# Optimization experiments

Hardware: AMD Instinct MI355X
Metric: run time of the kernel (lower is better)

Reference implementation:

```python
import math
import jax, jax.numpy as jnp
from jax import lax

D_MODEL = 1024
BATCH = 8
SEQ = 2048
DEPTH = 4
DEC_BATCH = 128
DEC_SEQ = 1
PAST_LEN = 16384

N_MIXERS = 3
LAYER_MIXER = tuple(i % N_MIXERS for i in range(DEPTH))
N_RET_LAYERS = LAYER_MIXER.count(0)
N_SSD_LAYERS = LAYER_MIXER.count(1)
N_HG_LAYERS = LAYER_MIXER.count(2)
EPS = 1e-6

RET_HEADS = D_MODEL // 256
RET_QK_DIM = D_MODEL // RET_HEADS
RET_V_DIM = 2 * RET_QK_DIM
RET_CHUNK = 128
ROPE_BASE = 10000.0

SSD_D_INNER = 2 * D_MODEL
SSD_HEAD_DIM = 64
SSD_HEADS = SSD_D_INNER // SSD_HEAD_DIM
SSD_GROUPS = 4
SSD_STATE = 128
SSD_CONV = 4
SSD_CONV_DIM = SSD_D_INNER + 2 * SSD_GROUPS * SSD_STATE
SSD_CHUNK = 128
DT_MIN = 0.001
DT_MAX = 0.1

HG_KEY_DIM = 128
HG_HEADS = D_MODEL // HG_KEY_DIM
HG_VAL_DIM = D_MODEL // HG_HEADS
HG_CHUNK = 64

D_FF = -(-8 * D_MODEL // (3 * 256)) * 256


def _rmsnorm(x, w=None):
    y = x * lax.rsqrt(jnp.mean(x * x, axis=-1, keepdims=True) + EPS)
    return y if w is None else y * w


def _rotary(x, pos):
    half = x.shape[-1] // 2
    inv = 1.0 / (ROPE_BASE ** (jnp.arange(half, dtype=jnp.float32) / half))
    ang = pos.astype(jnp.float32)[:, None] * inv[None, :]
    cos = jnp.cos(ang)[None, :, None, :]
    sin = jnp.sin(ang)[None, :, None, :]
    x1, x2 = x[..., :half], x[..., half:]
    return jnp.concatenate([x1 * cos - x2 * sin, x2 * cos + x1 * sin], axis=-1)


def _chunk_recurrence(q, k, v, log_a, h0, chunk):
    B, L = q.shape[0], q.shape[1]
    c = min(chunk, L)
    n = -(-L // c)
    pad = n * c - L

    def prep(t):
        t = t.astype(jnp.float32)
        if pad:
            t = jnp.pad(t, [(0, 0), (0, pad)] + [(0, 0)] * (t.ndim - 2))
        return jnp.moveaxis(t.reshape((B, n, c) + t.shape[2:]), 1, 0)

    qs, ks, vs, las = prep(q), prep(k), prep(v), prep(log_a)
    mask = jnp.tril(jnp.ones((c, c), dtype=bool))
    per_channel = log_a.ndim == 4

    def step(S, blk):
        qc, kc, vc, ac = blk
        cum = jnp.cumsum(ac, axis=1)
        tot = cum[:, -1]
        seg = cum[:, :, None] - cum[:, None]
        if per_channel:
            dec = jnp.exp(jnp.where(mask[None, :, :, None, None], seg, -jnp.inf))
            scores = jnp.einsum('bihk,bjhk,bijhk->bijh', qc, kc, dec)
            q_in = qc * jnp.exp(cum)
            k_out = kc * jnp.exp(tot[:, None] - cum)
            s_dec = jnp.exp(tot)[..., None]
        else:
            dec = jnp.exp(jnp.where(mask[None, :, :, None], seg, -jnp.inf))
            scores = jnp.einsum('bihk,bjhk->bijh', qc, kc) * dec
            q_in = qc * jnp.exp(cum)[..., None]
            k_out = kc * jnp.exp(tot[:, None] - cum)[..., None]
            s_dec = jnp.exp(tot)[..., None, None]
        o = jnp.einsum('bijh,bjhv->bihv', scores, vc) + jnp.einsum('bihk,bhkv->bihv', q_in, S)
        S = S * s_dec + jnp.einsum('bjhk,bjhv->bhkv', k_out, vc)
        return S, o

    S, o = lax.scan(step, h0.astype(jnp.float32), (qs, ks, vs, las))
    o = jnp.moveaxis(o, 0, 1).reshape((B, n * c) + o.shape[3:])[:, :L]
    return o, S


def _retention(h, pos, state, w_in, w_out):
    B, L, _ = h.shape
    qk = RET_HEADS * RET_QK_DIM
    vd = RET_HEADS * RET_V_DIM
    q, k, v, g = jnp.split(h @ w_in, [qk, 2 * qk, 2 * qk + vd], axis=-1)
    q = _rotary(q.reshape(B, L, RET_HEADS, RET_QK_DIM), pos)
    k = _rotary(k.reshape(B, L, RET_HEADS, RET_QK_DIM), pos) * (RET_QK_DIM ** -0.5)
    v = v.reshape(B, L, RET_HEADS, RET_V_DIM)
    log_gamma = jnp.log1p(-jnp.exp2(-5.0 - jnp.arange(RET_HEADS, dtype=jnp.float32)))
    log_a = jnp.broadcast_to(log_gamma, (B, L, RET_HEADS))
    o, new_state = _chunk_recurrence(q, k, v, log_a, state, RET_CHUNK)
    o = _rmsnorm(o).reshape(B, L, vd)
    return (jax.nn.silu(g) * o) @ w_out, new_state


def _ssd(h, state, conv_buf, w_in, conv_w, conv_b, dt_bias, a_log, d_skip, norm_w, w_out):
    B, L, _ = h.shape
    z, xbc, dt = jnp.split(h @ w_in, [SSD_D_INNER, SSD_D_INNER + SSD_CONV_DIM], axis=-1)
    xpad = jnp.concatenate([conv_buf.astype(jnp.float32), xbc], axis=1)
    conv = conv_b + sum(xpad[:, w:w + L] * conv_w[w] for w in range(SSD_CONV))
    new_buf = xpad[:, L:]
    xbc = jax.nn.silu(conv)
    gn = SSD_GROUPS * SSD_STATE
    xs, bm, cm = jnp.split(xbc, [SSD_D_INNER, SSD_D_INNER + gn], axis=-1)
    dt = jax.nn.softplus(dt + dt_bias)
    a = -jnp.exp(a_log.astype(jnp.float32))
    xs = xs.reshape(B, L, SSD_HEADS, SSD_HEAD_DIM)
    rep = SSD_HEADS // SSD_GROUPS
    bm = jnp.repeat(bm.reshape(B, L, SSD_GROUPS, SSD_STATE), rep, axis=2)
    cm = jnp.repeat(cm.reshape(B, L, SSD_GROUPS, SSD_STATE), rep, axis=2)
    y, new_state = _chunk_recurrence(cm, bm, xs * dt[..., None], dt * a, state, SSD_CHUNK)
    y = y + d_skip[:, None] * xs
    y = y.reshape(B, L, SSD_D_INNER) * jax.nn.silu(z)
    y = _rmsnorm(y.reshape(B, L, SSD_GROUPS, SSD_D_INNER // SSD_GROUPS)).reshape(B, L, SSD_D_INNER) * norm_w
    return y @ w_out, new_state, new_buf


def _hgrn2(h, state, lb, w_in, norm_w, w_out):
    B, L, _ = h.shape
    kd = HG_HEADS * HG_KEY_DIM
    vd = HG_HEADS * HG_VAL_DIM
    q, f, i, g = jnp.split(h @ w_in, [kd, 2 * kd, 2 * kd + vd], axis=-1)
    q = jax.nn.silu(q).reshape(B, L, HG_HEADS, HG_KEY_DIM) * (HG_KEY_DIM ** -0.5)
    f = lb + (1.0 - lb) * jax.nn.sigmoid(f)
    k = (1.0 - f).reshape(B, L, HG_HEADS, HG_KEY_DIM)
    log_a = jnp.log(f).reshape(B, L, HG_HEADS, HG_KEY_DIM)
    v = i.reshape(B, L, HG_HEADS, HG_VAL_DIM)
    o, new_state = _chunk_recurrence(q, k, v, log_a, state, HG_CHUNK)
    o = _rmsnorm(o, norm_w).reshape(B, L, vd) * jax.nn.silu(g)
    return o @ w_out, new_state


def _swiglu(h, w_in, w_out):
    gate, up = jnp.split(h @ w_in, 2, axis=-1)
    return (jax.nn.silu(gate) * up) @ w_out


def _trunk(x, c, pos0, h_ret, h_ssd, conv_buf, h_hg, p):
    B, L, _ = x.shape
    x = x.astype(jnp.float32)
    pos = pos0 + jnp.arange(L, dtype=jnp.int32)
    c_act = jax.nn.silu(c.astype(jnp.float32))
    lb = jnp.cumsum(jax.nn.softmax(p['hg_lb_logits'].astype(jnp.float32), axis=0), axis=0)
    lb = lb - lb[:1]
    new_ret, new_ssd, new_conv, new_hg = [], [], [], []
    for layer in range(DEPTH):
        mod = c_act @ p['w_ada'][layer] + p['b_ada'][layer]
        sh_m, sc_m, g_m, sh_f, sc_f, g_f = [m[:, None, :] for m in jnp.split(mod, 6, axis=-1)]
        h = _rmsnorm(x, p['norm_mix_pre'][layer]) * (1.0 + sc_m) + sh_m
        kind = LAYER_MIXER[layer]
        j = LAYER_MIXER[:layer].count(kind)
        if kind == 0:
            out, s = _retention(h, pos, h_ret[j], p['ret_w_in'][j], p['ret_w_out'][j])
            new_ret.append(s)
        elif kind == 1:
            out, s, buf = _ssd(h, h_ssd[j], conv_buf[j], p['ssd_w_in'][j], p['ssd_conv_w'][j],
                               p['ssd_conv_b'][j], p['ssd_dt_bias'][j], p['ssd_a_log'][j],
                               p['ssd_d'][j], p['ssd_norm'][j], p['ssd_w_out'][j])
            new_ssd.append(s)
            new_conv.append(buf)
        else:
            out, s = _hgrn2(h, h_hg[j], lb[layer], p['hg_w_in'][j], p['hg_norm'][j], p['hg_w_out'][j])
            new_hg.append(s)
        x = x + g_m * _rmsnorm(out, p['norm_mix_post'][layer])
        h = _rmsnorm(x, p['norm_ffn_pre'][layer]) * (1.0 + sc_f) + sh_f
        x = x + g_f * _rmsnorm(_swiglu(h, p['ffn_w_in'][layer], p['ffn_w_out'][layer]), p['norm_ffn_post'][layer])
    return x, jnp.stack(new_ret), jnp.stack(new_ssd), jnp.stack(new_conv), jnp.stack(new_hg)


def setup_inputs(seed: int = 0) -> dict:
    key = jax.random.key(seed)
    keys = iter(jax.random.split(key, 32))

    def nrm(shape, scale):
        return scale * jax.random.normal(next(keys), shape, jnp.float32)

    def gain(shape):
        return 1.0 + nrm(shape, 0.05)

    D = D_MODEL
    ret_in = 2 * RET_HEADS * RET_QK_DIM + 2 * RET_HEADS * RET_V_DIM
    ssd_in = 2 * SSD_D_INNER + 2 * SSD_GROUPS * SSD_STATE + SSD_HEADS
    hg_in = 2 * HG_HEADS * HG_KEY_DIM + 2 * HG_HEADS * HG_VAL_DIM
    dt = jnp.exp(jax.random.uniform(next(keys), (N_SSD_LAYERS, SSD_HEADS), jnp.float32,
                                    math.log(DT_MIN), math.log(DT_MAX)))
    a_log = jnp.log(jax.random.uniform(next(keys), (N_SSD_LAYERS, SSD_HEADS), jnp.float32, 1.0, 16.0))
    return {
        'x_prompt': nrm((BATCH, SEQ, D), 1.0),
        'x_sample': nrm((DEC_BATCH, DEC_SEQ, D), 1.0),
        'c_prompt': nrm((BATCH, D), 1.0),
        'c_sample': nrm((DEC_BATCH, D), 1.0),
        'state_ret': nrm((N_RET_LAYERS, DEC_BATCH, RET_HEADS, RET_QK_DIM, RET_V_DIM), 0.1),
        'state_ssd': nrm((N_SSD_LAYERS, DEC_BATCH, SSD_HEADS, SSD_STATE, SSD_HEAD_DIM), 0.1),
        'state_conv': nrm((N_SSD_LAYERS, DEC_BATCH, SSD_CONV - 1, SSD_CONV_DIM), 1.0),
        'state_hgrn': nrm((N_HG_LAYERS, DEC_BATCH, HG_HEADS, HG_KEY_DIM, HG_VAL_DIM), 0.3),
        'w_ada': nrm((DEPTH, D, 6 * D), 0.5 * D ** -0.5),
        'b_ada': nrm((DEPTH, 6 * D), 0.1),
        'norm_mix_pre': gain((DEPTH, D)),
        'norm_mix_post': gain((DEPTH, D)),
        'norm_ffn_pre': gain((DEPTH, D)),
        'norm_ffn_post': gain((DEPTH, D)),
        'ret_w_in': nrm((N_RET_LAYERS, D, ret_in), D ** -0.5),
        'ret_w_out': nrm((N_RET_LAYERS, RET_HEADS * RET_V_DIM, D), (RET_HEADS * RET_V_DIM) ** -0.5),
        'ssd_w_in': nrm((N_SSD_LAYERS, D, ssd_in), D ** -0.5),
        'ssd_conv_w': nrm((N_SSD_LAYERS, SSD_CONV, SSD_CONV_DIM), SSD_CONV ** -0.5),
        'ssd_conv_b': nrm((N_SSD_LAYERS, SSD_CONV_DIM), 0.02),
        'ssd_dt_bias': dt + jnp.log(-jnp.expm1(-dt)),
        'ssd_a_log': a_log,
        'ssd_d': gain((N_SSD_LAYERS, SSD_HEADS)),
        'ssd_norm': gain((N_SSD_LAYERS, SSD_D_INNER)),
        'ssd_w_out': nrm((N_SSD_LAYERS, SSD_D_INNER, D), SSD_D_INNER ** -0.5),
        'hg_w_in': nrm((N_HG_LAYERS, D, hg_in), D ** -0.5),
        'hg_lb_logits': nrm((DEPTH, HG_HEADS * HG_KEY_DIM), 1.0),
# ... rest of the reference not shown
```

## Files before the change

kernel.hip:

```cpp
#include <hip/hip_runtime.h>
#include <cstdio>
#include <cstdint>
namespace pg8 {
#define PG8_LAS __attribute__((address_space(3)))
typedef unsigned short bf16_t;
typedef short bf16x8 __attribute__((ext_vector_type(8)));
typedef float f32x4 __attribute__((ext_vector_type(4)));
typedef unsigned u32x4 __attribute__((ext_vector_type(4)));
constexpr int BM = 256, BK = 64, HALF = 128, HTB = HALF * BK * 2  , STAGE_BYTES = 8 * HTB, NXCD = 8, WGM = 8;

__host__ __device__ __forceinline__ int lds_byte(int r, int c) { const int st = (r >> 4) * 2 + (c >> 5), rr = r & 15, cc = c & 31, ob = rr * 64 + cc * 2; return st * 1024 + (ob ^ (((ob >> 9) & 1) << 5)); }
__host__ __device__ __forceinline__ void stage_rc(int b, int& R, int& C) { const int st = b / 1024, sb = b % 1024, swz = sb ^ (((sb >> 9) & 1) << 5); R = (st >> 1) * 16 + swz / 64; C = (st & 1) * 32 + (swz % 64) / 2; }
__host__ __device__ __forceinline__ int perm32(int rho) { const int n = rho >> 4, i = rho & 15; return 8 * (i >> 2) + 4 * n + (i & 3); }

struct Unit { int pm, pn; };
struct Gemm { const bf16_t* A; const bf16_t* Bt; int M, N, K; };

struct StaticOrder {
    int nM, nN, nwg, G, c;
    __host__ __device__ void init(int M, int N, int G_, int c_) { nM = M / BM; nN = N / BM; nwg = nM * nN; G = G_; c = c_; }
    __host__ __device__ bool next(int i, Unit& u) const {
        const long L = (long)i * G + c; if (L >= nwg) return false;
        int wgid = (int)L; { const int q = nwg / NXCD, r = nwg % NXCD, xcd = wgid % NXCD, off = wgid / NXCD; wgid = (xcd < r ? xcd * (q + 1) : r * (q + 1) + (xcd - r) * q) + off; }
        const int nig = WGM * nN, gid = wgid / nig, fm = gid * WGM, gsz = (nM - fm) < WGM ? (nM - fm) : WGM;
// ... 600 lines not shown
    for (int o = F.tid * 16; o < Cf::VS * Cf::RSK; o += 512 * 16) *(LAS v4u*)(F.lds + Cf::ST + o) = (v4u){0u, 0u, 0u, 0u};
}
template <class Cf> __device__ __forceinline__ void rec_store_state(Frame& F, const f32x4 (&S)[Cf::KPW][Cf::VS / 16], float* dst, int ldv) {
    const int fr = F.lane & 15, fq = F.lane >> 4;
#pragma unroll
    for (int ki = 0; ki < Cf::KPW; ++ki) { const int kt = F.wave + 8 * ki;
#pragma unroll
        for (int vt = 0; vt < Cf::VS / 16; ++vt)
#pragma unroll
            for (int r = 0; r < 4; ++r) dst[(size_t)(16 * kt + 4 * fq + r) * ldv + 16 * vt + fr] = S[ki][vt][r]; }
}

struct CfRet { static constexpr int C = 64, KD = 256, VS = 64, KPW = 2, RSK = 528, RSV = 144, RSP = 144; static constexpr bool CH = false;
    static constexpr int QA = 0, KA = 33792, QB = QA, KB = KA, V = 67584, VB = 76800, PM = 86016, ST = 95232, CUM = 129024, DS = 0, END = 129280; };
static_assert(CfRet::END <= SCR_BYTES, "ret lds");
struct RetOut { bf16* dst;
    __device__ __forceinline__ void operator()(int tok, int i, int vv0, const f32x4 o) const { *(GAS v2u*)(dst + (size_t)tok * 2048 + vv0) = pack4v(o); } };
__device__ __forceinline__ void ret_prompt_item(Frame& F, int item, const bf16* Q, const bf16* K, const bf16* V, bf16* RO, float* st_out) {
    const int b = item >> 5, h = (item >> 3) & 3, vs = item & 7, tid = F.tid;
    const float lg = logf(1.f - exp2f(-5.f - (float)h));
    LAS float* cum = (LAS float*)(F.lds + CfRet::CUM);
    __syncthreads();
    if (tid < 64) cum[tid] = (float)(tid + 1) * lg;
    f32x4 S[CfRet::KPW][4];
    rec_zero_state<CfRet>(F, S);
    const bf16* qg = Q + (size_t)(b * SEQ) * 1024 + h * 256; const bf16* kg = K + (size_t)(b * SEQ) * 1024 + h * 256; const bf16* vg = V + (size_t)(b * SEQ) * 2048 + h * 512 + vs * 64;
    const RetOut out{RO + (size_t)(b * SEQ) * 2048 + h * 512 + vs * 64};
    v4u qr[4], kr[4], vr;
#pragma unroll
    for (int i = 0; i < 4; ++i) { const int pc = tid + 512 * i, row = pc >> 5, c16 = pc & 31; qr[i] = *(const GAS v4u*)(qg + (size_t)row * 1024 + c16 * 8); kr[i] = *(const GAS v4u*)(kg + (size_t)row * 1024 + c16 * 8); }
    vr = *(const GAS v4u*)(vg + (size_t)(tid >> 3) * 2048 + (tid & 7) * 8);
    const float vsc = __expf((float)(63 - (tid >> 3)) * lg);
    for (int c = 0; c < SEQ / 64; ++c) {
#pragma unroll
        for (int i = 0; i < 4; ++i) { const int pc = tid + 512 * i, row = pc >> 5, c16 = pc & 31;
            *(LAS v4u*)(F.lds + CfRet::QA + row * 528 + c16 * 16) = qr[i]; *(LAS v4u*)(F.lds + CfRet::KA + row * 528 + c16 * 16) = kr[i]; }
        { const int row = tid >> 3, c16 = tid & 7; *(LAS v4u*)(F.lds + CfRet::V + row * 144 + c16 * 16) = vr;
          float f[8]; unpack8(vr, f);
#pragma unroll
          for (int e = 0; e < 8; ++e) f[e] *= vsc;
          *(LAS v4u*)(F.lds + CfRet::VB + row * 144 + c16 * 16) = pack8(f); }
        if (c + 1 < SEQ / 64) { const size_t r0 = (size_t)(c + 1) * 64;
#pragma unroll
            for (int i = 0; i < 4; ++i) { const int pc = tid + 512 * i, row = pc >> 5, c16 = pc & 31; qr[i] = *(const GAS v4u*)(qg + (r0 + row) * 1024 + c16 * 8); kr[i] = *(const GAS v4u*)(kg + (r0 + row) * 1024 + c16 * 8); }
            vr = *(const GAS v4u*)(vg + (r0 + (tid >> 3)) * 2048 + (tid & 7) * 8); }
        __syncthreads();
        rec_step<CfRet>(F.lds, F.wave, F.lane, S, cum, out, c * 64);
    }
    rec_store_state<CfRet>(F, S, st_out + ((size_t)(b * 4 + h) * 256) * 512 + vs * 64, 512);
}
__device__ __forceinline__ void ret_sample_items(Frame& F, const bf16* Q, const bf16* K, const bf16* V, bf16* RO, const float* st_in, float* st_out) {
    LAS float* qk = (LAS float*)F.lds; LAS float* red = qk + 512;
    const int tid = F.tid, lane = F.lane, w = F.wave;
    for (int item = F.vcu; item < MS * 4; item += F.G) {
        const int bs = item >> 2, h = item & 3; const size_t row = MPR + bs;
        __syncthreads();
        qk[tid] = tid < 256 ? bf2f(Q[row * 1024 + h * 256 + tid]) : bf2f(K[row * 1024 + h * 256 + (tid - 256)]);
        float v[8]; unpack8(*(const GAS v4u*)(V + row * 2048 + h * 512 + 8 * lane), v);
        __syncthreads();
        const float g = 1.f - exp2f(-5.f - (float)h);
        const float* sin = st_in + ((size_t)(bs * 4 + h) * 256) * 512 + 8 * lane; float* sout = st_out + ((size_t)(bs * 4 + h) * 256) * 512 + 8 * lane;
        float o[8];
#pragma unroll
        for (int e = 0; e < 8; ++e) o[e] = 0.f;
#pragma unroll 8
        for (int r = 0; r < 32; ++r) { const int kk = 32 * w + r;
            f32x4 s0 = __builtin_nontemporal_load((const GAS f32x4*)(sin + (size_t)kk * 512)), s1 = __builtin_nontemporal_load((const GAS f32x4*)(sin + (size_t)kk * 512 + 4));
            const float kf = qk[256 + kk], qf = qk[kk];
#pragma unroll
            for (int e = 0; e < 4; ++e) { s0[e] = g * s0[e] + kf * v[e]; s1[e] = g * s1[e] + kf * v[4 + e]; o[e] += s0[e] * qf; o[4 + e] += s1[e] * qf; }
            __builtin_nontemporal_store(s0, (GAS f32x4*)(sout + (size_t)kk * 512)); __builtin_nontemporal_store(s1, (GAS f32x4*)(sout + (size_t)kk * 512 + 4)); }
#pragma unroll
        for (int e = 0; e < 8; ++e) red[w * 512 + 8 * lane + e] = o[e];
        __syncthreads();
        float acc = 0.f;
#pragma unroll
        for (int ww = 0; ww < 8; ++ww) acc += red[ww * 512 + tid];
        RO[row * 2048 + h * 512 + tid] = (bf16)(cvt_pk_bf16(acc, acc) & 0xffffu);
    }
    __syncthreads();
}

struct CfSsd { static constexpr int C = 64, KD = 128, VS = 64, KPW = 1, RSK = 272, RSV = 144, RSP = 144; static constexpr bool CH = false;
    static constexpr int QA = 0, KA = 17408, QB = QA, KB = KA, V = 34816, VB = 44032, PM = 53248, ST = 62464, XS = 79872, CUM = 89088, CW = 89600, DS = 0, END = 96000; };
static_assert(CfSsd::END <= SCR_BYTES, "ssd lds");
struct SsdOut { bf16* dst; const LAS unsigned char* xs; float Dh;
    __device__ __forceinline__ void operator()(int tok, int i, int vv0, const f32x4 o) const {
        const v2u xw = *(const LAS v2u*)(xs + i * 144 + vv0 * 2);
        const f32x4 x = (f32x4){bflo(xw.x), bfhi(xw.x), bflo(xw.y), bfhi(xw.y)};
        *(GAS v2u*)(dst + (size_t)tok * 2048 + vv0) = pack4v(o + x * Dh); } };
__device__ __forceinline__ int ssd_gcol(int lch, int head, int grp) { return lch < 64 ? head * 64 + lch : (lch < 192 ? 2048 + grp * 128 + (lch - 64) : 2560 + grp * 128 + (lch - 192)); }
__device__ __forceinline__ void ssd_prompt_item(Frame& F, int item, const bf16* XBC, const float* DT, bf16* T, float* st_out,
                                                const float* conv_w, const float* conv_b, const float* dt_bias, const float* a_log, const float* d_skip) {
    const int b = item >> 5, head = item & 31, grp = head >> 3, tid = F.tid, lane = F.lane, w = F.wave;
    const float a = -expf(a_log[head]), dtb = dt_bias[head], Dh = d_skip[head];
    LAS float* cw = (LAS float*)(F.lds + CfSsd::CW); LAS float* cumb = (LAS float*)(F.lds + CfSsd::CUM);
    __syncthreads();
    for (int idx = tid; idx < 1600; idx += 512) { const int tap = idx / 320, lch = idx - tap * 320, gch = ssd_gcol(lch, head, grp); cw[idx] = tap < 4 ? conv_w[tap * 3072 + gch] : conv_b[gch]; }
    f32x4 S[CfSsd::KPW][4];
    rec_zero_state<CfSsd>(F, S);
    const bf16* xg = XBC + (size_t)(b * SEQ) * 3072; const float* dtg = DT + (size_t)(b * SEQ) * 32 + head;
    const SsdOut out{T + (size_t)(b * SEQ) * 2048 + head * 64, F.lds + CfSsd::XS, Dh};
#define SSD_CUM(cc) do { if (w == 0) { const int tk_ = (cc) * 64 + lane; float v_ = softplusf_(dtg[(size_t)tk_ * 32] + dtb) * a; \
        _Pragma("unroll") for (int o_ = 1; o_ < 64; o_ <<= 1) { const float u_ = __shfl_up(v_, o_); if (lane >= o_) v_ += u_; } cumb[((cc) & 1) * 64 + lane] = v_; } } while (0)
    SSD_CUM(0);
    __syncthreads();
    for (int c = 0; c < SEQ / 64; ++c) {
        const LAS float* cum = cumb + (c & 1) * 64; const float tot = cum[63];
#pragma unroll 1
        for (int r = 0; r < 5; ++r) { const int op = tid + 512 * r, i = op / 40, cg = op - i * 40, lch = 8 * cg, gcol = ssd_gcol(lch, head, grp), tok = c * 64 + i;
            float acc[8];
#pragma unroll
            for (int e = 0; e < 8; ++e) acc[e] = cw[4 * 320 + lch + e];
#pragma unroll
            for (int tap = 0; tap < 4; ++tap) { const int tk = tok - 3 + tap;
                if (tk >= 0) { float x[8]; unpack8(*(const GAS v4u*)(xg + (size_t)tk * 3072 + gcol), x);
#pragma unroll
                    for (int e = 0; e < 8; ++e) acc[e] += x[e] * cw[tap * 320 + lch + e]; } }
#pragma unroll
            for (int e = 0; e < 8; ++e) acc[e] = siluf_(acc[e]);
            if (cg < 8) { const float dtv = softplusf_(dtg[(size_t)tok * 32] + dtb), wj = dtv * __expf(tot - cum[i]);
                *(LAS v4u*)(F.lds + CfSsd::XS + i * 144 + lch * 2) = pack8(acc);
                float f[8];
#pragma unroll
                for (int e = 0; e < 8; ++e) f[e] = acc[e] * dtv;
                *(LAS v4u*)(F.lds + CfSsd::V + i * 144 + lch * 2) = pack8(f);
#pragma unroll
                for (int e = 0; e < 8; ++e) f[e] = acc[e] * wj;
                *(LAS v4u*)(F.lds + CfSsd::VB + i * 144 + lch * 2) = pack8(f); }
            else if (cg < 24) *(LAS v4u*)(F.lds + CfSsd::KA + i * 272 + (lch - 64) * 2) = pack8(acc);
            else *(LAS v4u*)(F.lds + CfSsd::QA + i * 272 + (lch - 192) * 2) = pack8(acc);
        }
        if (c + 1 < SEQ / 64) SSD_CUM(c + 1);
        __syncthreads();
        rec_step<CfSsd>(F.lds, w, lane, S, cum, out, c * 64);
    }
#undef SSD_CUM
    rec_store_state<CfSsd>(F, S, st_out + ((size_t)(b * 32 + head) * 128) * 64, 64);
}
__device__ __forceinline__ void ssd_sample_items(Frame& F, const bf16* XBC, const float* DT, bf16* T, const float* st_in, float* st_out, const float* conv_st,
                                                 const float* conv_w, const float* conv_b, const float* dt_bias, const float* a_log, const float* d_skip) {
    const int gw = F.vcu * NWAVES + F.wave, NGW = F.G * NWAVES, lane = F.lane;
    LAS float* scr = (LAS float*)(F.lds + F.wave * 2048);
    __syncthreads();
    for (int item = gw; item < MS * 32; item += NGW) {
        const int bs = item >> 5, head = item & 31, grp = head >> 3; const size_t row = MPR + bs;
        asm volatile("" ::: "memory");
#pragma unroll
        for (int r = 0; r < 5; ++r) { const int lch = lane + 64 * r, gch = ssd_gcol(lch, head, grp);
            float acc = conv_b[gch];
#pragma unroll
            for (int tap = 0; tap < 3; ++tap) acc += conv_st[((size_t)bs * 3 + tap) * 3072 + gch] * conv_w[tap * 3072 + gch];
            acc += bf2f(XBC[row * 3072 + gch]) * conv_w[3 * 3072 + gch];
            scr[lch] = siluf_(acc); }
        LDS_WAIT();
        const float dtv = softplusf_(DT[row * 32 + head] + dt_bias[head]), dA = __expf(dtv * -expf(a_log[head])), Dh = d_skip[head];
        const int v4 = (lane & 15) * 4, kq = lane >> 4;
        const f32x4 xs4 = (f32x4){scr[v4], scr[v4 + 1], scr[v4 + 2], scr[v4 + 3]}, xd = xs4 * dtv;
        const float* sin = st_in + ((size_t)(bs * 32 + head) * 128) * 64 + v4; float* sout = st_out + ((size_t)(bs * 32 + head) * 128) * 64 + v4;
        f32x4 y = (f32x4){0.f, 0.f, 0.f, 0.f};
#pragma unroll 8
        for (int i = 0; i < 32; ++i) { const int kk = 4 * i + kq;
            f32x4 s = __builtin_nontemporal_load((const GAS f32x4*)(sin + (size_t)kk * 64));
            s = s * dA + xd * scr[64 + kk];
            __builtin_nontemporal_store(s, (GAS f32x4*)(sout + (size_t)kk * 64));
            y = y + s * scr[192 + kk]; }
#pragma unroll
        for (int e = 0; e < 4; ++e) { y[e] += __shfl_xor(y[e], 16); y[e] += __shfl_xor(y[e], 32); }
        if (lane < 16) *(GAS v2u*)(T + row * 2048 + head * 64 + v4) = pack4v(y + xs4 * Dh);
        LDS_WAIT();
    }
    __syncthreads();
}
__device__ __forceinline__ void ssd_conv_out(Frame& F, const bf16* XBC, const float* conv_st, float* outp, float* outs) {
    const int NP_ = BP * 3 * 3072, NS_ = MS * 3 * 3072;
    for (int idx = F.vcu * 512 + F.tid; idx < NP_ + NS_; idx += F.G * 512) {
        if (idx < NP_) { const int b = idx / 9216, rem = idx - b * 9216, wi = rem / 3072, ch = rem - wi * 3072; outp[idx] = bf2f(XBC[(size_t)(b * SEQ + SEQ - 3 + wi) * 3072 + ch]); }
        else { const int k = idx - NP_, bs = k / 9216, rem = k - bs * 9216, wi = rem / 3072, ch = rem - wi * 3072;
            outs[k] = wi < 2 ? conv_st[((size_t)bs * 3 + wi + 1) * 3072 + ch] : bf2f(XBC[(size_t)(MPR + bs) * 3072 + ch]); }
    }
}

struct CfHg { static constexpr int C = 32, KD = 128, VS = 32, KPW = 1, RSK = 272, RSV = 80, RSP = 80; static constexpr bool CH = true;
    static constexpr int QA = 0, KA = 8704, QB = 17408, KB = 26112, V = 34816, VB = V, PM = 37376, ST = 39936, DS = 48640, PART = 49152, CUM = 0, END = 51200; };
static_assert(CfHg::END <= SCR_BYTES, "hgrn lds");
struct HgOut { bf16* dst;
    __device__ __forceinline__ void operator()(int tok, int i, int vv0, const f32x4 o) const { *(GAS v2u*)(dst + (size_t)tok * 1024 + vv0) = pack4v(o); } };
__device__ __forceinline__ void st_bf16_lds(LAS unsigned char* p, float x) { *(LAS unsigned short*)p = (unsigned short)(cvt_pk_bf16(x, x) & 0xffffu); }
__device__ __forceinline__ void hg_prompt_item(Frame& F, int item, const bf16* HQ, const float* LA, const bf16* HV, bf16* RO, float* st_out) {
    const int b = item >> 5, h = (item >> 2) & 7, vs = item & 3, tid = F.tid, kk = tid & 127, tg = tid >> 7;
    LAS float* part = (LAS float*)(F.lds + CfHg::PART); LAS float* dsv = (LAS float*)(F.lds + CfHg::DS);
    __syncthreads();
    f32x4 S[CfHg::KPW][2];
    rec_zero_state<CfHg>(F, S);
    const size_t base = (size_t)(b * SEQ) * 1024 + h * 128;
    const HgOut out{RO + base + vs * 32};
    float la[8]; unsigned short qr[8]; v4u vr = (v4u){0u, 0u, 0u, 0u};
#pragma unroll
    for (int e = 0; e < 8; ++e) { const size_t ix = base + (size_t)(8 * tg + e) * 1024 + kk; la[e] = LA[ix]; qr[e] = HQ[ix]; }
    if (tid < 128) vr = *(const GAS v4u*)(HV + base + (size_t)(tid >> 2) * 1024 + vs * 32 + (tid & 3) * 8);
    for (int c = 0; c < SEQ / 32; ++c) {
        float lc[8]; lc[0] = la[0];
#pragma unroll
        for (int e = 1; e < 8; ++e) lc[e] = lc[e - 1] + la[e];
        part[tg * 128 + kk] = lc[7];
        __syncthreads();
        const float p0 = part[kk], p1 = part[128 + kk], p2 = part[256 + kk], p3 = part[384 + kk];
        const float off = (tg > 0 ? p0 : 0.f) + (tg > 1 ? p1 : 0.f) + (tg > 2 ? p2 : 0.f), tot = (p0 + p1) + (p2 + p3), ref = p0 + p1;
#pragma unroll
        for (int e = 0; e < 8; ++e) { const int i = 8 * tg + e; const float cm = off + lc[e], kf = 1.f - __expf(la[e]), qv = bf2f(qr[e]);
            const float ea = __expf(fminf(fmaxf(cm - ref, -80.f), 80.f)), eb = __expf(fminf(fmaxf(ref - cm, -80.f), 80.f));
            st_bf16_lds(F.lds + CfHg::QA + i * 272 + kk * 2, qv * ea); st_bf16_lds(F.lds + CfHg::KA + i * 272 + kk * 2, kf * eb);
            st_bf16_lds(F.lds + CfHg::QB + i * 272 + kk * 2, qv * __expf(cm)); st_bf16_lds(F.lds + CfHg::KB + i * 272 + kk * 2, kf * __expf(tot - cm)); }
        if (tg == 0) dsv[kk] = __expf(tot);
        if (tid < 128) *(LAS v4u*)(F.lds + CfHg::V + (tid >> 2) * 80 + (tid & 3) * 16) = vr;
        if (c + 1 < SEQ / 32) { const size_t b2 = base + (size_t)(c + 1) * 32 * 1024;
#pragma unroll
            for (int e = 0; e < 8; ++e) { const size_t ix = b2 + (size_t)(8 * tg + e) * 1024 + kk; la[e] = LA[ix]; qr[e] = HQ[ix]; }
            if (tid < 128) vr = *(const GAS v4u*)(HV + b2 + (size_t)(tid >> 2) * 1024 + vs * 32 + (tid & 3) * 8); }
        __syncthreads();
        rec_step<CfHg>(F.lds, F.wave, F.lane, S, (const LAS float*)nullptr, out, c * 32);
    }
    rec_store_state<CfHg>(F, S, st_out + ((size_t)(b * 8 + h) * 128) * 128 + vs * 32, 128);
}
__device__ __forceinline__ void hg_sample_items(Frame& F, const bf16* HQ, const float* LA, const bf16* HV, bf16* RO, const float* st_in, float* st_out) {
    const int gw = F.vcu * NWAVES + F.wave, NGW = F.G * NWAVES, lane = F.lane;
    LAS float* scr = (LAS float*)(F.lds + F.wave * 2048);
    __syncthreads();
    for (int item = gw; item < MS * 16; item += NGW) {
        const int bs = item >> 4, h = (item >> 1) & 7, vh = item & 1; const size_t rb = (size_t)(MPR + bs) * 1024 + h * 128;
        asm volatile("" ::: "memory");
#pragma unroll
        for (int r = 0; r < 2; ++r) { const int kk = lane + 64 * r; scr[kk] = __expf(LA[rb + kk]); scr[128 + kk] = bf2f(HQ[rb + kk]); }
        LDS_WAIT();
        const int v4 = (lane & 15) * 4, kq = lane >> 4;
        const v2u iw = *(const GAS v2u*)(HV + rb + vh * 64 + v4);
        const f32x4 iv = (f32x4){bflo(iw.x), bfhi(iw.x), bflo(iw.y), bfhi(iw.y)};
        const float* sin = st_in + ((size_t)(bs * 8 + h) * 128) * 128 + vh * 64 + v4; float* sout = st_out + ((size_t)(bs * 8 + h) * 128) * 128 + vh * 64 + v4;
        f32x4 o = (f32x4){0.f, 0.f, 0.f, 0.f};
#pragma unroll 8
        for (int i = 0; i < 32; ++i) { const int kk = 4 * i + kq; const float f = scr[kk];
            f32x4 s = __builtin_nontemporal_load((const GAS f32x4*)(sin + (size_t)kk * 128));
            s = s * f + iv * (1.f - f);
            __builtin_nontemporal_store(s, (GAS f32x4*)(sout + (size_t)kk * 128));
            o = o + s * scr[128 + kk]; }
#pragma unroll
        for (int e = 0; e < 4; ++e) { o[e] += __shfl_xor(o[e], 16); o[e] += __shfl_xor(o[e], 32); }
        if (lane < 16) *(GAS v2u*)(RO + rb + vh * 64 + v4) = pack4v(o);
        LDS_WAIT();
    }
    __syncthreads();
}

__device__ __forceinline__ void p0_transpose_item(const float* W, int K, int N, bf16* WT, LAS float* scr, int item, int lane, bool inter) {
    const int nblk = N / 32, kb = item / nblk, nb = item - kb * nblk, k0 = 64 * kb, n0 = 32 * nb;
    int s0 = n0; if (inter) { const int t = n0 >> 8, j = n0 & 255; s0 = j < 128 ? 128 * t + j : DFF + 128 * t + (j - 128); }
#pragma unroll 8
    for (int i = 0; i < 32; ++i) { const int kk = 2 * i + (lane >> 5); scr[kk * 33 + (lane & 31)] = W[(size_t)(k0 + kk) * N + s0 + (lane & 31)]; }
    LDS_WAIT(); asm volatile("" ::: "memory");
    const int c = lane & 7;
#pragma unroll
    for (int j = 0; j < 4; ++j) { const int n = (lane >> 3) + 8 * j; const LAS float* s = scr + (8 * c) * 33 + n;
        v4u o; o.x = cvt_pk_bf16(s[0 * 33], s[1 * 33]); o.y = cvt_pk_bf16(s[2 * 33], s[3 * 33]); o.z = cvt_pk_bf16(s[4 * 33], s[5 * 33]); o.w = cvt_pk_bf16(s[6 * 33], s[7 * 33]);
        *(GAS v4u*)(WT + (size_t)(n0 + n) * K + k0 + 8 * c) = o; }
    LDS_WAIT(); asm volatile("" ::: "memory");
}
__device__ __forceinline__ void p0_matrix(Frame& F, const float* W, int K, int N, bf16* WT, bool inter, int& itbase) {
    const int gw = F.vcu * NWAVES + F.wave, NGW = F.G * NWAVES, nit = (K / 64) * (N / 32);
    LAS float* scr = (LAS float*)(F.lds + F.wave * 16384);
    int first = (gw - itbase) % NGW; if (first < 0) first += NGW;
    for (int it = first; it < nit; it += NGW) p0_transpose_item(W, K, N, WT, scr, it, F.lane, inter);
    itbase += nit;
}

#ifndef REP_PROMPT
#define REP_PROMPT 1
#endif
#ifndef REP_SAMPLE
#define REP_SAMPLE 1
#endif
#ifndef REP_GEMM
#define REP_GEMM 1
#endif
#ifndef REP_GN
#define REP_GN 1
#endif
#ifndef REP_P0
#define REP_P0 1
#endif
#ifndef REP_SKINNY
#define REP_SKINNY 1
#endif
#define REPEAT(n) _Pragma("unroll 1") for (int rep_ = 0; rep_ < (n); ++rep_)
struct Args { const float* in[30]; float* out; unsigned char* ws; int ph_lo, ph_hi; };
enum { I_XP = 0, I_XS, I_CP, I_CS, I_SRET, I_SSSD, I_SCONV, I_SHG, I_WADA, I_BADA, I_NMPRE, I_NMPOST, I_NFPRE, I_NFPOST, I_RETIN, I_RETOUT, I_SSDIN, I_CONVW, I_CONVB, I_DTB, I_ALOG, I_SSDD,
       I_SSDNORM, I_SSDOUT, I_HGIN, I_HGLB, I_HGNORM, I_HGOUT, I_FFNIN, I_FFNOUT };
constexpr int N_PHASES = 3 + 8 * 4;

__global__ void __launch_bounds__(NWAVES * 64, 2) mk_fwd(Args args) {
    extern __shared__ __attribute__((aligned(16))) unsigned char lds_raw[];
    Frame F;
    F.lds = (LAS unsigned char*)lds_raw;
    F.tid = threadIdx.x; F.lane = F.tid & 63; F.wave = __builtin_amdgcn_readfirstlane(F.tid >> 6);
    F.G = gridDim.x; { const int bx = blockIdx.x; F.vcu = (F.G % 8 == 0) ? (bx % 8) * (F.G / 8) + bx / 8 : bx; }
    unsigned char* ws = args.ws;
    gu32* ctl = (gu32*)(ws + WS_CTL);
    for (int u = F.tid; u < (LDS_BYTES - LDSCTL_OFF) / 4; u += NWAVES * 64) ((LAS unsigned*)(F.lds + LDSCTL_OFF))[u] = 0u;
    __syncthreads();
    XcdBarrier bar; bar.bar = (unsigned*)(ctl + CW_BAR); bar.x = 0; bar.st = nullptr;
    if (MK_N_LAUNCHES == 1) bar = xcd_barrier_post((unsigned*)(ctl + CW_BAR), (volatile LAS unsigned*)(F.lds + LDSCTL_OFF) + 8);
    const int lo = args.ph_lo, hi = args.ph_hi;
#define IN(k) (lo <= (k) && (k) < hi)
#define SEAM(k) do { if (IN((k) + 1)) xcd_barrier(bar); } while (0)
#define INP(i) (args.in[i])
    float* const out = args.out;
    float* const X = out + O_Y;
    bf16* const Hb = (bf16*)(ws + WS_H); bf16* const RO = (bf16*)(ws + WS_RO); bf16* const GO = (bf16*)(ws + WS_GO); bf16* const OUTB = (bf16*)(ws + WS_OUT); bf16* const ACT = (bf16*)(ws + WS_ACT);
    float* const MOD = (float*)(ws + WS_MOD); float* const LB = (float*)(ws + WS_LB);
    bf16* const CACT = (bf16*)(ws + WS_CACT);
    bf16* const WADA = (bf16*)(ws + WS_WADA);
    unsigned char* const PJ = ws + WS_PROJ;

    if (IN(0)) { REPEAT(REP_P0) {
        int itb = 0;
#pragma unroll 1
        for (int l = 0; l < 4; ++l) p0_matrix(F, INP(I_WADA) + (size_t)l * D * NMOD, D, NMOD, WADA + (size_t)l * NMOD * D, false, itb);
#pragma unroll 1
        for (int j = 0; j < 2; ++j) p0_matrix(F, INP(I_RETIN) + (size_t)j * D * RET_IN, D, RET_IN, (bf16*)(ws + WS_WRETIN) + (size_t)j * RET_IN * D, false, itb);
#pragma unroll 1
        for (int j = 0; j < 2; ++j) p0_matrix(F, INP(I_RETOUT) + (size_t)j * 2048 * D, 2048, D, (bf16*)(ws + WS_WRETOUT) + (size_t)j * D * 2048, false, itb);
        p0_matrix(F, INP(I_SSDIN), D, SSD_IN, (bf16*)(ws + WS_WSSDIN), false, itb);
        p0_matrix(F, INP(I_SSDOUT), 2048, D, (bf16*)(ws + WS_WSSDOUT), false, itb);
        p0_matrix(F, INP(I_HGIN), D, HG_IN, (bf16*)(ws + WS_WHGIN), false, itb);
        p0_matrix(F, INP(I_HGOUT), D, D, (bf16*)(ws + WS_WHGOUT), false, itb);
#pragma unroll 1
        for (int l = 0; l < 4; ++l) p0_matrix(F, INP(I_FFNIN) + (size_t)l * D * FFN_IN, D, FFN_IN, (bf16*)(ws + WS_WFFNIN) + (size_t)l * FFN_IN * D, true, itb);
#pragma unroll 1
        for (int l = 0; l < 4; ++l) p0_matrix(F, INP(I_FFNOUT) + (size_t)l * DFF * D, DFF, D, (bf16*)(ws + WS_WFFNOUT) + (size_t)l * D * DFF, false, itb);
        for (int idx = F.vcu * 512 + F.tid; idx < 256 * 128; idx += F.G * 512) { const int row = idx >> 7, c8 = (idx & 127) * 8; v4u o = (v4u){0u, 0u, 0u, 0u};
            if (row < NCOND) { const float* src = row < BP ? INP(I_CP) + (size_t)row * D : INP(I_CS) + (size_t)(row - BP) * D;
                const f32x4 a = *(const GAS f32x4*)(src + c8), b = *(const GAS f32x4*)(src + c8 + 4); o = pack8v(silu4(a), silu4(b)); }
            *(GAS v4u*)(CACT + (size_t)row * D + c8) = o; }
        for (int idx = F.vcu * 512 + F.tid; idx < 1024; idx += F.G * 512) { const float* lg = INP(I_HGLB);
            const float l0 = lg[idx], l1 = lg[1024 + idx], l2 = lg[2048 + idx], l3 = lg[3072 + idx], m = fmaxf(fmaxf(l0, l1), fmaxf(l2, l3));
            const float e0 = expf(l0 - m), e1 = expf(l1 - m), e2 = expf(l2 - m), e3 = expf(l3 - m); LB[idx] = (e1 + e2) / ((e0 + e1) + (e2 + e3)); }
        }
        SEAM(0);
    }
    if (IN(1)) {
        const EmitMod E{MOD, INP(I_BADA)};
        REPEAT(REP_SKINNY) skinny_gemm<8>(F, CACT, D, 2, NCOND, 0, WADA, (NMODALL / 256) * 8, false, E, 0, F.G);
        SEAM(1);
    }
    if (IN(2)) {
        resnorm_phase<0>(F, INP(I_XP), INP(I_XS), X, nullptr, Hb, MOD, nullptr, 0, INP(I_NMPRE), 0 * NMOD + 0 * D, 0 * NMOD + 1 * D);
        SEAM(2);
    }

#define MAIN_GEMM(EmitT, eobj, Aptr, Btptr, N_, K_) do { pg8::Gemm g_{(const pg8::bf16_t*)(Aptr), (const pg8::bf16_t*)(Btptr), MPR, (N_), (K_)}; pg8::StaticOrder S_; S_.init(MPR, (N_), F.G, (int)blockIdx.x); \
        const EpiGen<EmitT> E_{eobj}; _Pragma("unroll") for (int rg_ = 0; rg_ < REP_GEMM; ++rg_) pg8::gemm_phase<EpiGen<EmitT>, pg8::StaticOrder, PG8_ALIGN, PG8_SP2>(F.lds, g_, S_, E_); } while (0)
#define FFN_BLOCK(L, pb, LASTL) do { \
    if (IN((pb) + 4)) { resnorm_phase<1>(F, nullptr, nullptr, X, OUTB, Hb, MOD, INP(I_NMPOST) + (L) * D, (L) * NMOD + 2 * D, INP(I_NFPRE) + (L) * D, (L) * NMOD + 3 * D, (L) * NMOD + 4 * D); SEAM((pb) + 4); } \
    if (IN((pb) + 5)) { const bf16* wt_ = (const bf16*)(ws + WS_WFFNIN) + (size_t)(L) * FFN_IN * D; const EmitFfnIn e_{ACT}; \
        MAIN_GEMM(EmitFfnIn, e_, Hb, wt_, FFN_IN, D); REPEAT(REP_SKINNY) skinny_gemm<8>(F, Hb + (size_t)MPR * D, D, 1, MS, MPR, wt_, (FFN_IN / 256) * 8, false, e_, F.G / 2, F.G / 2); SEAM((pb) + 5); } \
    if (IN((pb) + 6)) { const bf16* wt_ = (const bf16*)(ws + WS_WFFNOUT) + (size_t)(L) * D * DFF; const EmitOut e_{OUTB}; \
        MAIN_GEMM(EmitOut, e_, ACT, wt_, D, DFF); REPEAT(REP_SKINNY) skinny_gemm<4>(F, ACT + (size_t)MPR * DFF, DFF, 2, MS, MPR, wt_, (D / 256) * 8, false, e_, 0, F.G); SEAM((pb) + 6); } \
    if (IN((pb) + 7)) { if (LASTL) resnorm_phase<2>(F, nullptr, nullptr, X, OUTB, Hb, MOD, INP(I_NFPOST) + (L) * D, (L) * NMOD + 5 * D, nullptr, 0, 0); \
        else resnorm_phase<1>(F, nullptr, nullptr, X, OUTB, Hb, MOD, INP(I_NFPOST) + (L) * D, (L) * NMOD + 5 * D, INP(I_NMPRE) + ((L) + 1) * D, ((L) + 1) * NMOD + 0 * D, ((L) + 1) * NMOD + 1 * D); \
        if (!(LASTL)) SEAM((pb) + 7); } } while (0)
#define OUT_PROJ(pb, wt, K_) do { if (IN((pb) + 3)) { const EmitOut e_{OUTB}; MAIN_GEMM(EmitOut, e_, GO, (wt), D, (K_)); REPEAT(REP_SKINNY) skinny_gemm<4>(F, GO + (size_t)MPR * (K_), (K_), 2, MS, MPR, (wt), (D / 256) * 8, false, e_, 0, F.G); SEAM((pb) + 3); } } while (0)
#define RET_LAYER(L, J, pb) do { \
    bf16* const Qp_ = (bf16*)(PJ + PJ_RET_Q); bf16* const Kp_ = (bf16*)(PJ + PJ_RET_K); bf16* const Vp_ = (bf16*)(PJ + PJ_RET_V); bf16* const SGp_ = (bf16*)(PJ + PJ_RET_SG); \
    if (IN((pb) + 0)) { const bf16* wt_ = (const bf16*)(ws + WS_WRETIN) + (size_t)(J) * RET_IN * D; const EmitRetIn e_{Qp_, Kp_, Vp_, SGp_}; \
        MAIN_GEMM(EmitRetIn, e_, Hb, wt_, RET_IN, D); REPEAT(REP_SKINNY) skinny_gemm<8>(F, Hb + (size_t)MPR * D, D, 1, MS, MPR, wt_, (RET_IN / 256) * 8, false, e_, 0, F.G); SEAM((pb) + 0); } \
    if (IN((pb) + 1)) { REPEAT(REP_PROMPT) for (int item = F.vcu; item < 256; item += F.G) ret_prompt_item(F, item, Qp_, Kp_, Vp_, RO, out + O_RETP + (size_t)(J) * 8 * 4 * 256 * 512); \
        REPEAT(REP_SAMPLE) ret_sample_items(F, Qp_, Kp_, Vp_, RO, INP(I_SRET) + (size_t)(J) * 128 * 4 * 256 * 512, out + O_RETS + (size_t)(J) * 128 * 4 * 256 * 512); SEAM((pb) + 1); } \
    if (IN((pb) + 2)) { REPEAT(REP_GN) gatenorm_phase<0>(F, RO, SGp_, GO, nullptr); SEAM((pb) + 2); } \
    OUT_PROJ(pb, (const bf16*)(ws + WS_WRETOUT) + (size_t)(J) * D * 2048, 2048); \
    } while (0)

    RET_LAYER(0, 0, 3);
    FFN_BLOCK(0, 3, false);
    {
        constexpr int pb = 11;
        bf16* const SZ_ = (bf16*)(PJ + PJ_SSD_SZ); bf16* const XBC_ = (bf16*)(PJ + PJ_SSD_XBC); float* const DT_ = (float*)(PJ + PJ_SSD_DT);
        if (IN(pb + 0)) { const bf16* wt_ = (const bf16*)(ws + WS_WSSDIN); const EmitSsdIn e_{SZ_, XBC_}; const EmitDt ed_{DT_};
            MAIN_GEMM(EmitSsdIn, e_, Hb, wt_, SSD_INM, D);
            REPEAT(REP_SKINNY) skinny_gemm<8>(F, Hb + (size_t)MPR * D, D, 1, MS, MPR, wt_, (SSD_INM / 256) * 8, false, e_, 0, F.G);
            REPEAT(REP_SKINNY) skinny_gemm<8>(F, Hb, D, MT / 128, MT, 0, wt_, 1, true, ed_, 100, 129);
            SEAM(pb + 0); }
        if (IN(pb + 1)) {
            REPEAT(REP_PROMPT) for (int item = F.vcu; item < 256; item += F.G) ssd_prompt_item(F, item, XBC_, DT_, RO, out + O_SSDP, INP(I_CONVW), INP(I_CONVB), INP(I_DTB), INP(I_ALOG), INP(I_SSDD));
            REPEAT(REP_SAMPLE) ssd_sample_items(F, XBC_, DT_, RO, INP(I_SSSD), out + O_SSDS, INP(I_SCONV), INP(I_CONVW), INP(I_CONVB), INP(I_DTB), INP(I_ALOG), INP(I_SSDD));
            ssd_conv_out(F, XBC_, INP(I_SCONV), out + O_CONVP, out + O_CONVS);
            SEAM(pb + 1); }
        if (IN(pb + 2)) { REPEAT(REP_GN) gatenorm_phase<1>(F, RO, SZ_, GO, INP(I_SSDNORM)); SEAM(pb + 2); }
        OUT_PROJ(pb, (const bf16*)(ws + WS_WSSDOUT), 2048);
    }
    FFN_BLOCK(1, 11, false);
    {
        constexpr int pb = 19;
        bf16* const HQ_ = (bf16*)(PJ + PJ_HG_Q); float* const LA_ = (float*)(PJ + PJ_HG_LA); bf16* const HV_ = (bf16*)(PJ + PJ_HG_V); bf16* const HSG_ = (bf16*)(PJ + PJ_HG_SG);
        if (IN(pb + 0)) { const bf16* wt_ = (const bf16*)(ws + WS_WHGIN); const EmitHgIn e_{HQ_, HV_, HSG_, LA_, LB};
            MAIN_GEMM(EmitHgIn, e_, Hb, wt_, HG_IN, D); REPEAT(REP_SKINNY) skinny_gemm<8>(F, Hb + (size_t)MPR * D, D, 1, MS, MPR, wt_, (HG_IN / 256) * 8, false, e_, 0, F.G); SEAM(pb + 0); }
        if (IN(pb + 1)) {
            REPEAT(REP_PROMPT) for (int item = F.vcu; item < 256; item += F.G) hg_prompt_item(F, item, HQ_, LA_, HV_, RO, out + O_HGP);
            REPEAT(REP_SAMPLE) hg_sample_items(F, HQ_, LA_, HV_, RO, INP(I_SHG), out + O_HGS);
            SEAM(pb + 1); }
        if (IN(pb + 2)) { REPEAT(REP_GN) gatenorm_phase<2>(F, RO, HSG_, GO, INP(I_HGNORM)); SEAM(pb + 2); }
        OUT_PROJ(pb, (const bf16*)(ws + WS_WHGOUT), 1024);
    }
    FFN_BLOCK(2, 19, false);
    RET_LAYER(3, 1, 27);
    FFN_BLOCK(3, 27, true);
#undef IN
#undef SEAM
}

extern "C" void kernel_launch(void* const* d_in, const int* in_sizes, int n_in, void* d_out, int out_size, void* d_ws, size_t ws_size, hipStream_t stream) {
    static int grid = 0;
    if (grid == 0) {
        if (n_in != 30 || (size_t)out_size != O_END || ws_size < WS_END) { fprintf(stderr, "kernel_launch: unexpected shapes (n_in %d out %d ws %zu)\n", n_in, out_size, ws_size); grid = -1; return; }
        int dev = 0, cus = 0, per_cu = 0;
        if (hipGetDevice(&dev) != hipSuccess || hipDeviceGetAttribute(&cus, hipDeviceAttributeMultiprocessorCount, dev) != hipSuccess) { grid = -1; return; }
        if (hipFuncSetAttribute((const void*)mk_fwd, hipFuncAttributeMaxDynamicSharedMemorySize, LDS_BYTES) != hipSuccess) { fprintf(stderr, "kernel_launch: hipFuncSetAttribute failed\n"); grid = -1; return; }
        if (hipOccupancyMaxActiveBlocksPerMultiprocessor(&per_cu, (const void*)mk_fwd, NWAVES * 64, LDS_BYTES) != hipSuccess || per_cu < 1) { fprintf(stderr, "kernel_launch: occupancy query says %d\n", per_cu); }
        (void)hipGetLastError();
        grid = cus;
    }
    if (grid < 0) return;
    if (hipMemsetAsync((char*)d_ws + WS_CTL, 0, CTL_ZERO_BYTES, stream) != hipSuccess) { fprintf(stderr, "kernel_launch: memset failed\n"); return; }
    Args a{};
    for (int i = 0; i < 30; ++i) a.in[i] = (const float*)d_in[i];
    a.out = (float*)d_out; a.ws = (unsigned char*)d_ws;
#if MK_N_LAUNCHES == 1
    a.ph_lo = 0; a.ph_hi = N_PHASES;
    hipLaunchKernelGGL(mk_fwd, dim3(grid), dim3(NWAVES * 64), LDS_BYTES, stream, a);
#else
    for (int p = 0; p < N_PHASES; ++p) { a.ph_lo = p; a.ph_hi = p + 1; hipLaunchKernelGGL(mk_fwd, dim3(grid), dim3(NWAVES * 64), LDS_BYTES, stream, a); }
#endif
    const hipError_t le = hipPeekAtLastError();
    if (le != hipSuccess) fprintf(stderr, "kernel_launch: launch failed: %s\n", hipGetErrorName(le));
}
```

Before: 3.967 ms.

## Stage raw SSD conv rows in LDS with register prefetch and register-resident conv weights

The SSD prompt scan now keeps the depthwise conv weights and bias in registers instead of an LDS table. The next chunk's 67 raw x/B/C rows and dt values are prefetched into registers while the current chunk is processed, then staged into LDS. The convolution then slides a 3-row window per thread, so each raw row is read from global memory once instead of four times. This removes redundant global loads and hides load latency, at the cost of more registers (weights, raw buffer, window) and extra LDS space. It also adds separate per-mixer repeat macros for profiling.

```diff
diff --git a/kernel.hip b/kernel.hip
--- a/kernel.hip
+++ b/kernel.hip
@@ -706,7 +706,7 @@
 }
 
 struct CfSsd { static constexpr int C = 64, KD = 128, VS = 64, KPW = 1, RSK = 272, RSV = 144, RSP = 144; static constexpr bool CH = false;
-    static constexpr int QA = 0, KA = 17408, QB = QA, KB = KA, V = 34816, VB = 44032, PM = 53248, ST = 62464, XS = 79872, CUM = 89088, CW = 89600, DS = 0, END = 96000; };
+    static constexpr int QA = 0, KA = 17408, QB = QA, KB = KA, V = 34816, VB = 44032, PM = 53248, ST = 62464, XS = 79872, CUM = 89088, DTV = 89600, RAW = 90112, RSR = 656, DS = 0, END = RAW + 67 * 656; };
 static_assert(CfSsd::END <= SCR_BYTES, "ssd lds");
 struct SsdOut { bf16* dst; const LAS unsigned char* xs; float Dh;
     __device__ __forceinline__ void operator()(int tok, int i, int vv0, const f32x4 o) const {
@@ -718,48 +718,64 @@
                                                 const float* conv_w, const float* conv_b, const float* dt_bias, const float* a_log, const float* d_skip) {
     const int b = item >> 5, head = item & 31, grp = head >> 3, tid = F.tid, lane = F.lane, w = F.wave;
     const float a = -expf(a_log[head]), dtb = dt_bias[head], Dh = d_skip[head];
-    LAS float* cw = (LAS float*)(F.lds + CfSsd::CW); LAS float* cumb = (LAS float*)(F.lds + CfSsd::CUM);
-    __syncthreads();
-    for (int idx = tid; idx < 1600; idx += 512) { const int tap = idx / 320, lch = idx - tap * 320, gch = ssd_gcol(lch, head, grp); cw[idx] = tap < 4 ? conv_w[tap * 3072 + gch] : conv_b[gch]; }
+    LAS float* cumb = (LAS float*)(F.lds + CfSsd::CUM); LAS float* dtvb = (LAS float*)(F.lds + CfSsd::DTV);
+    __syncthreads();
     f32x4 S[CfSsd::KPW][4];
     rec_zero_state<CfSsd>(F, S);
     const bf16* xg = XBC + (size_t)(b * SEQ) * 3072; const float* dtg = DT + (size_t)(b * SEQ) * 32 + head;
     const SsdOut out{T + (size_t)(b * SEQ) * 2048 + head * 64, F.lds + CfSsd::XS, Dh};
-#define SSD_CUM(cc) do { if (w == 0) { const int tk_ = (cc) * 64 + lane; float v_ = softplusf_(dtg[(size_t)tk_ * 32] + dtb) * a; \
-        _Pragma("unroll") for (int o_ = 1; o_ < 64; o_ <<= 1) { const float u_ = __shfl_up(v_, o_); if (lane >= o_) v_ += u_; } cumb[((cc) & 1) * 64 + lane] = v_; } } while (0)
+    const bool conv_thr = tid < 440; const int cg = tid % 40, tb = tid / 40, gcolc = ssd_gcol(8 * cg, head, grp);
+    float wr[4][8], br[8];
+#pragma unroll
+    for (int e = 0; e < 8; ++e) { br[e] = conv_b[gcolc + e];
+#pragma unroll
+        for (int tap = 0; tap < 4; ++tap) wr[tap][e] = conv_w[tap * 3072 + gcolc + e]; }
+    const bool stg_thr = tid < 480; const int r0 = tid / 40;
+    v4u raw[6];
+#define SSD_LOAD_RAW(cc) do { const bf16* rp_ = xg + ((long)((cc) * 64 - 3 + r0) * 3072 + gcolc); _Pragma("unroll") for (int k_ = 0; k_ < 6; ++k_) { const int row_ = r0 + 12 * k_, tk_ = (cc) * 64 - 3 + row_; \
+        raw[k_] = (v4u){0u, 0u, 0u, 0u}; if (stg_thr && row_ < 67 && tk_ >= 0) raw[k_] = *(const GAS v4u*)(rp_ + (long)k_ * 12 * 3072); } } while (0)
+#define SSD_CUM(cc) do { if (w == 0) { const float dtv_ = softplusf_(dtn + dtb); float v_ = dtv_ * a; \
+        _Pragma("unroll") for (int o_ = 1; o_ < 64; o_ <<= 1) { const float u_ = __shfl_up(v_, o_); if (lane >= o_) v_ += u_; } cumb[((cc) & 1) * 64 + lane] = v_; dtvb[((cc) & 1) * 64 + lane] = dtv_; } } while (0)
+    float dtn = 0.f;
+    if (w == 0) dtn = dtg[(size_t)lane * 32];
     SSD_CUM(0);
-    __syncthreads();
+    if (w == 0) dtn = dtg[(size_t)(64 + lane) * 32];
+    SSD_LOAD_RAW(0);
     for (int c = 0; c < SEQ / 64; ++c) {
-        const LAS float* cum = cumb + (c & 1) * 64; const float tot = cum[63];
-#pragma unroll 1
-        for (int r = 0; r < 5; ++r) { const int op = tid + 512 * r, i = op / 40, cg = op - i * 40, lch = 8 * cg, gcol = ssd_gcol(lch, head, grp), tok = c * 64 + i;
-            float acc[8];
-#pragma unroll
-            for (int e = 0; e < 8; ++e) acc[e] = cw[4 * 320 + lch + e];
-#pragma unroll
-            for (int tap = 0; tap < 4; ++tap) { const int tk = tok - 3 + tap;
-                if (tk >= 0) { float x[8]; unpack8(*(const GAS v4u*)(xg + (size_t)tk * 3072 + gcol), x);
-#pragma unroll
-                    for (int e = 0; e < 8; ++e) acc[e] += x[e] * cw[tap * 320 + lch + e]; } }
-#pragma unroll
-            for (int e = 0; e < 8; ++e) acc[e] = siluf_(acc[e]);
-            if (cg < 8) { const float dtv = softplusf_(dtg[(size_t)tok * 32] + dtb), wj = dtv * __expf(tot - cum[i]);
-                *(LAS v4u*)(F.lds + CfSsd::XS + i * 144 + lch * 2) = pack8(acc);
-                float f[8];
-#pragma unroll
-                for (int e = 0; e < 8; ++e) f[e] = acc[e] * dtv;
-                *(LAS v4u*)(F.lds + CfSsd::V + i * 144 + lch * 2) = pack8(f);
-#pragma unroll
-                for (int e = 0; e < 8; ++e) f[e] = acc[e] * wj;
-                *(LAS v4u*)(F.lds + CfSsd::VB + i * 144 + lch * 2) = pack8(f); }
-            else if (cg < 24) *(LAS v4u*)(F.lds + CfSsd::KA + i * 272 + (lch - 64) * 2) = pack8(acc);
-            else *(LAS v4u*)(F.lds + CfSsd::QA + i * 272 + (lch - 192) * 2) = pack8(acc);
+#pragma unroll
+        for (int k = 0; k < 6; ++k) { const int row = r0 + 12 * k; if (stg_thr && row < 67) *(LAS v4u*)(F.lds + CfSsd::RAW + row * CfSsd::RSR + cg * 16) = raw[k]; }
+        if (c + 1 < SEQ / 64) { SSD_CUM(c + 1); if (w == 0 && c + 2 < SEQ / 64) dtn = dtg[(size_t)((c + 2) * 64 + lane) * 32]; SSD_LOAD_RAW(c + 1); }
+        __syncthreads();
+        const LAS float* cum = cumb + (c & 1) * 64; const LAS float* dtv = dtvb + (c & 1) * 64; const float tot = cum[63];
+        if (conv_thr) {
+            float win[3][8];
+#pragma unroll
+            for (int r = 0; r < 3; ++r) unpack8(*(const LAS v4u*)(F.lds + CfSsd::RAW + (6 * tb + r) * CfSsd::RSR + cg * 16), win[r]);
+#pragma unroll
+            for (int k = 0; k < 6; ++k) { const int i = 6 * tb + k;
+                if (i < 64) {
+                    float x3[8], acc[8]; unpack8(*(const LAS v4u*)(F.lds + CfSsd::RAW + (i + 3) * CfSsd::RSR + cg * 16), x3);
+#pragma unroll
+                    for (int e = 0; e < 8; ++e) { acc[e] = br[e] + win[0][e] * wr[0][e] + win[1][e] * wr[1][e] + win[2][e] * wr[2][e] + x3[e] * wr[3][e]; acc[e] = siluf_(acc[e]);
+                        win[0][e] = win[1][e]; win[1][e] = win[2][e]; win[2][e] = x3[e]; }
+                    if (cg < 8) { const float dv = dtv[i], wj = dv * __expf(tot - cum[i]);
+                        *(LAS v4u*)(F.lds + CfSsd::XS + i * 144 + cg * 16) = pack8(acc);
+                        float f[8];
+#pragma unroll
+                        for (int e = 0; e < 8; ++e) f[e] = acc[e] * dv;
+                        *(LAS v4u*)(F.lds + CfSsd::V + i * 144 + cg * 16) = pack8(f);
+#pragma unroll
+                        for (int e = 0; e < 8; ++e) f[e] = acc[e] * wj;
+                        *(LAS v4u*)(F.lds + CfSsd::VB + i * 144 + cg * 16) = pack8(f); }
+                    else if (cg < 24) *(LAS v4u*)(F.lds + CfSsd::KA + i * 272 + (cg - 8) * 16) = pack8(acc);
+                    else *(LAS v4u*)(F.lds + CfSsd::QA + i * 272 + (cg - 24) * 16) = pack8(acc);
+                } }
         }
-        if (c + 1 < SEQ / 64) SSD_CUM(c + 1);
         __syncthreads();
         rec_step<CfSsd>(F.lds, w, lane, S, cum, out, c * 64);
     }
 #undef SSD_CUM
+#undef SSD_LOAD_RAW
     rec_store_state<CfSsd>(F, S, st_out + ((size_t)(b * 32 + head) * 128) * 64, 64);
 }
 __device__ __forceinline__ void ssd_sample_items(Frame& F, const bf16* XBC, const float* DT, bf16* T, const float* st_in, float* st_out, const float* conv_st,
@@ -899,6 +915,12 @@
 
 #ifndef REP_PROMPT
 #define REP_PROMPT 1
+#endif
+#ifndef REP_PROMPT_SSD
+#define REP_PROMPT_SSD REP_PROMPT
+#endif
+#ifndef REP_PROMPT_HG
+#define REP_PROMPT_HG REP_PROMPT
 #endif
 #ifndef REP_SAMPLE
 #define REP_SAMPLE 1
@@ -1014,7 +1036,7 @@
             REPEAT(REP_SKINNY) skinny_gemm<8>(F, Hb, D, MT / 128, MT, 0, wt_, 1, true, ed_, 100, 129);
             SEAM(pb + 0); }
         if (IN(pb + 1)) {
-            REPEAT(REP_PROMPT) for (int item = F.vcu; item < 256; item += F.G) ssd_prompt_item(F, item, XBC_, DT_, RO, out + O_SSDP, INP(I_CONVW), INP(I_CONVB), INP(I_DTB), INP(I_ALOG), INP(I_SSDD));
+            REPEAT(REP_PROMPT_SSD) for (int item = F.vcu; item < 256; item += F.G) ssd_prompt_item(F, item, XBC_, DT_, RO, out + O_SSDP, INP(I_CONVW), INP(I_CONVB), INP(I_DTB), INP(I_ALOG), INP(I_SSDD));
             REPEAT(REP_SAMPLE) ssd_sample_items(F, XBC_, DT_, RO, INP(I_SSSD), out + O_SSDS, INP(I_SCONV), INP(I_CONVW), INP(I_CONVB), INP(I_DTB), INP(I_ALOG), INP(I_SSDD));
             ssd_conv_out(F, XBC_, INP(I_SCONV), out + O_CONVP, out + O_CONVS);
             SEAM(pb + 1); }
@@ -1028,7 +1050,7 @@
         if (IN(pb + 0)) { const bf16* wt_ = (const bf16*)(ws + WS_WHGIN); const EmitHgIn e_{HQ_, HV_, HSG_, LA_, LB};
             MAIN_GEMM(EmitHgIn, e_, Hb, wt_, HG_IN, D); REPEAT(REP_SKINNY) skinny_gemm<8>(F, Hb + (size_t)MPR * D, D, 1, MS, MPR, wt_, (HG_IN / 256) * 8, false, e_, 0, F.G); SEAM(pb + 0); }
         if (IN(pb + 1)) {
-            REPEAT(REP_PROMPT) for (int item = F.vcu; item < 256; item += F.G) hg_prompt_item(F, item, HQ_, LA_, HV_, RO, out + O_HGP);
+            REPEAT(REP_PROMPT_HG) for (int item = F.vcu; item < 256; item += F.G) hg_prompt_item(F, item, HQ_, LA_, HV_, RO, out + O_HGP);
             REPEAT(REP_SAMPLE) hg_sample_items(F, HQ_, LA_, HV_, RO, INP(I_SHG), out + O_HGS);
             SEAM(pb + 1); }
         if (IN(pb + 2)) { REPEAT(REP_GN) gatenorm_phase<2>(F, RO, HSG_, GO, INP(I_HGNORM)); SEAM(pb + 2); }
```

New measurement: 3.786 ms. 4.6% less time.
